# Optimization experiments

Hardware: AMD Instinct MI355X
Metric: run time of the kernel (lower is better)

Reference implementation:

```python
"""Two layers of a hybrid chunk-causal streaming-encoder trunk.

Each layer (sandwich RMSNorm around every sub-layer):
  h   = RMSNorm_pre(x)
  u   = h @ W_in                       single combined projection, columns split among head groups
  A   = chunked attention (own chunk + 8 previous chunks) with learned clipped relative-position bias
  Bc  = Conformer conv module (GLU -> causal depthwise conv w=31 -> LayerNorm -> swish)
  C   = chunkwise-recurrent multi-scale retention with swish output gate
  x   = x + RMSNorm_post(concat(A, Bc, C) @ W_out)
  x   = x + RMSNorm_post2(relu(RMSNorm_pre2(x) @ W_up)^2 @ W_down)

Input  x: (BATCH, SEQ, D_MODEL) float32; parameters stacked with a leading DEPTH axis.
Output:   (BATCH, SEQ, D_MODEL).
"""
import jax, jax.numpy as jnp
from jax import lax

D_MODEL = 1024
BATCH = 4
SEQ = 8192
DEPTH = 2

CHUNK = 64
HEAD_DIM = 64
ATT_HEADS = 6
ATT_WIDTH = ATT_HEADS * HEAD_DIM
ATT_LEFT_CHUNKS = 8
ATT_BAND = (ATT_LEFT_CHUNKS + 1) * CHUNK
REL_CLIP = 128
CONV_WIDTH = D_MODEL // 4
CONV_KERNEL = 31
RET_HEADS = 6
RET_WIDTH = RET_HEADS * HEAD_DIM
D_MIX = ATT_WIDTH + CONV_WIDTH + RET_WIDTH
D_IN = 3 * ATT_WIDTH + 2 * CONV_WIDTH + 4 * RET_WIDTH
SPLITS = (ATT_WIDTH, 2 * ATT_WIDTH, 3 * ATT_WIDTH,
          3 * ATT_WIDTH + 2 * CONV_WIDTH,
          3 * ATT_WIDTH + 2 * CONV_WIDTH + RET_WIDTH,
          3 * ATT_WIDTH + 2 * CONV_WIDTH + 2 * RET_WIDTH,
          3 * ATT_WIDTH + 2 * CONV_WIDTH + 3 * RET_WIDTH)
D_FF = 4 * D_MODEL
ROPE_BASE = 10000.0
EPS = 1e-6
NEG_INF = -1e30


def rms_norm(x, g):
    xf = x.astype(jnp.float32)
    y = xf * lax.rsqrt(jnp.mean(xf * xf, axis=-1, keepdims=True) + EPS)
    return (y * g.astype(jnp.float32)).astype(x.dtype)


def layer_norm(x):
    xf = x.astype(jnp.float32)
    mu = jnp.mean(xf, axis=-1, keepdims=True)
    var = jnp.mean(jnp.square(xf - mu), axis=-1, keepdims=True)
    return (xf - mu) * lax.rsqrt(var + EPS)


def chunk_attention(q, k, v, rel_bias):
    """q,k,v: (B,S,ATT_WIDTH); rel_bias: (ATT_HEADS, 2*REL_CLIP+1)."""
    b, s, _ = q.shape
    nc = s // CHUNK
    shp = (b, nc, CHUNK, ATT_HEADS, HEAD_DIM)
    q = q.reshape(shp) * (HEAD_DIM ** -0.5)
    k = k.reshape(shp)
    v = v.reshape(shp)
    pad = ((0, 0), (ATT_LEFT_CHUNKS, 0), (0, 0), (0, 0), (0, 0))
    kp, vp = jnp.pad(k, pad), jnp.pad(v, pad)
    band_idx = jnp.arange(nc)[:, None] + jnp.arange(ATT_LEFT_CHUNKS + 1)[None, :]
    kb = kp[:, band_idx].reshape(b, nc, ATT_BAND, ATT_HEADS, HEAD_DIM)
    vb = vp[:, band_idx].reshape(b, nc, ATT_BAND, ATT_HEADS, HEAD_DIM)
    scores = jnp.einsum('bnqhd,bnkhd->bnhqk', q, kb).astype(jnp.float32)
    qpos = jnp.arange(CHUNK)
    kpos = jnp.arange(ATT_BAND)
    rel = qpos[:, None] + ATT_LEFT_CHUNKS * CHUNK - kpos[None, :]
    rel_idx = jnp.clip(rel, -REL_CLIP, REL_CLIP) + REL_CLIP
    bias = rel_bias[:, rel_idx].astype(jnp.float32)
    key_chunk = jnp.arange(nc)[:, None] + (kpos // CHUNK)[None, :] - ATT_LEFT_CHUNKS
    valid = key_chunk >= 0
    scores = jnp.where(valid[None, :, None, None, :], scores + bias[None, None], NEG_INF)
    p = jax.nn.softmax(scores, axis=-1).astype(v.dtype)
    o = jnp.einsum('bnhqk,bnkhd->bnqhd', p, vb)
    return o.reshape(b, s, ATT_WIDTH)


def conv_module(u, conv_w, conv_b, ln_g, ln_b):
    """u: (B,S,2*CONV_WIDTH) -> (B,S,CONV_WIDTH). Final pointwise projection is W_out."""
    a, gate = jnp.split(u, 2, axis=-1)
    y = a * jax.nn.sigmoid(gate)
    y = jnp.pad(y, ((0, 0), (CONV_KERNEL - 1, 0), (0, 0)))
    y = lax.conv_general_dilated(y, conv_w[:, None, :], (1,), 'VALID',
                                 dimension_numbers=('NWC', 'WIO', 'NWC'),
                                 feature_group_count=CONV_WIDTH) + conv_b
    y = layer_norm(y) * ln_g.astype(jnp.float32) + ln_b.astype(jnp.float32)
    return jax.nn.silu(y).astype(u.dtype)


def rotary(x, pos):
    """x: (B,S,H,D); pos: (S,) float32."""
    half = HEAD_DIM // 2
    inv = 1.0 / (ROPE_BASE ** jnp.linspace(0.0, 1.0, half, dtype=jnp.float32))
    ang = pos[:, None] * inv[None, :]
    cos = jnp.cos(ang)[None, :, None, :]
    sin = jnp.sin(ang)[None, :, None, :]
    x1 = x[..., :half].astype(jnp.float32)
    x2 = x[..., half:].astype(jnp.float32)
    out = jnp.concatenate([x1 * cos - x2 * sin, x2 * cos + x1 * sin], axis=-1)
    return out.astype(x.dtype)


def retention(q, k, v, g):
    """Chunkwise-recurrent multi-scale retention. q,k,v,g: (B,S,RET_WIDTH)."""
    b, s, _ = q.shape
    nc = s // CHUNK
    dt = q.dtype
    pos = jnp.arange(s, dtype=jnp.float32)
    q = rotary(q.reshape(b, s, RET_HEADS, HEAD_DIM), pos)
    k = rotary(k.reshape(b, s, RET_HEADS, HEAD_DIM), pos) * (HEAD_DIM ** -0.5)
    shp = (b, nc, CHUNK, RET_HEADS, HEAD_DIM)
    qc, kc, vc = q.reshape(shp), k.reshape(shp), v.reshape(shp)
    log_g = jnp.log1p(-(2.0 ** (-5.0 - jnp.arange(RET_HEADS, dtype=jnp.float32))))
    idx = jnp.arange(CHUNK, dtype=jnp.float32)
    diff = idx[:, None] - idx[None, :]
    intra = jnp.where(diff >= 0, jnp.exp(jnp.maximum(diff, 0.0) * log_g[:, None, None]), 0.0)
    xi = jnp.exp((idx + 1.0)[None, :] * log_g[:, None]).astype(dt)
    zeta = jnp.exp((CHUNK - 1.0 - idx)[None, :] * log_g[:, None]).astype(dt)
    gamma_c = jnp.exp(CHUNK * log_g).astype(dt)
    sc = jnp.einsum('bnihd,bnjhd->bnhij', qc, kc) * intra.astype(dt)
    y_intra = jnp.einsum('bnhij,bnjhe->bnihe', sc, vc)
    kv = jnp.einsum('bnjhd,hj,bnjhe->nbhde', kc, zeta, vc)

    def step(state, kv_n):
        return state * gamma_c[None, :, None, None] + kv_n, state

    _, state_prev = lax.scan(step, jnp.zeros_like(kv[0]), kv)
    y_cross = jnp.einsum('bnihd,hi,nbhde->bnihe', qc, xi, state_prev)
    y = (y_intra + y_cross).reshape(b, s, RET_HEADS, HEAD_DIM)
    y = layer_norm(y).reshape(b, s, RET_WIDTH)
    return (jax.nn.silu(g.astype(jnp.float32)) * y).astype(dt)


def hybrid_layer(x, g_mix_pre, g_mix_post, g_mlp_pre, g_mlp_post, w_in, rel_bias,
                 conv_w, conv_b, conv_ln_g, conv_ln_b, w_out, w_up, w_down):
    h = rms_norm(x, g_mix_pre)
    u = h @ w_in
    aq, ak, av, cu, rq, rk, rv, rg = jnp.split(u, SPLITS, axis=-1)
    y_att = chunk_attention(aq, ak, av, rel_bias)
    y_conv = conv_module(cu, conv_w, conv_b, conv_ln_g, conv_ln_b)
    y_ret = retention(rq, rk, rv, rg)
    mix = jnp.concatenate([y_att, y_conv, y_ret], axis=-1) @ w_out
    x = x + rms_norm(mix, g_mix_post)
    h = rms_norm(x, g_mlp_pre)
    f = jnp.square(jax.nn.relu(h @ w_up)) @ w_down
    return x + rms_norm(f, g_mlp_post)


def setup_inputs(seed: int = 0) -> dict:
    key = jax.random.key(seed)
    ks = jax.random.split(key, 16)
    f32 = jnp.float32

    def nrm(k, shape, scale):
        return jax.random.normal(k, shape, f32) * scale

    def gain(k, shape):
        return 1.0 + nrm(k, shape, 0.02)

    return {
        "x": nrm(ks[0], (BATCH, SEQ, D_MODEL), 1.0),
        "norm_mix_pre": gain(ks[1], (DEPTH, D_MODEL)),
        "norm_mix_post": gain(ks[2], (DEPTH, D_MODEL)),
        "norm_mlp_pre": gain(ks[3], (DEPTH, D_MODEL)),
        "norm_mlp_post": gain(ks[4], (DEPTH, D_MODEL)),
        "w_in": nrm(ks[5], (DEPTH, D_MODEL, D_IN), D_MODEL ** -0.5),
        "attn_rel_bias": nrm(ks[6], (DEPTH, ATT_HEADS, 2 * REL_CLIP + 1), 0.5),
        "conv_w": nrm(ks[7], (DEPTH, CONV_KERNEL, CONV_WIDTH), CONV_KERNEL ** -0.5),
        "conv_b": nrm(ks[8], (DEPTH, CONV_WIDTH), 0.02),
        "conv_ln_g": gain(ks[9], (DEPTH, CONV_WIDTH)),
        "conv_ln_b": nrm(ks[10], (DEPTH, CONV_WIDTH), 0.02),
        "w_out": nrm(ks[11], (DEPTH, D_MIX, D_MODEL), D_MIX ** -0.5),
        "w_up": nrm(ks[12], (DEPTH, D_MODEL, D_FF), D_MODEL ** -0.5),
        "w_down": nrm(ks[13], (DEPTH, D_FF, D_MODEL), D_FF ** -0.5),
    }


def reference(x, norm_mix_pre, norm_mix_post, norm_mlp_pre, norm_mlp_post, w_in,
              attn_rel_bias, conv_w, conv_b, conv_ln_g, conv_ln_b, w_out, w_up, w_down):
    for l in range(DEPTH):
        x = hybrid_layer(x, norm_mix_pre[l], norm_mix_post[l], norm_mlp_pre[l], norm_mlp_post[l],
                         w_in[l], attn_rel_bias[l], conv_w[l], conv_b[l], conv_ln_g[l],
                         conv_ln_b[l], w_out[l], w_up[l], w_down[l])
    return x
```

## Files before the change

### kernel.hip

```cpp
#include <hip/hip_runtime.h>
#include <hip/hip_cooperative_groups.h>
#include <cstdio>
#include <cstdint>
#include <cmath>
namespace cg = cooperative_groups;
namespace pg8 {
#define PG8_LAS __attribute__((address_space(3)))
typedef unsigned short bf16_t;
typedef short bf16x8 __attribute__((ext_vector_type(8)));
typedef float f32x4 __attribute__((ext_vector_type(4)));
typedef unsigned u32x4 __attribute__((ext_vector_type(4)));
constexpr int BM = 256, BK = 64, HALF = 128, HTB = HALF * BK * 2  , STAGE_BYTES = 8 * HTB, NXCD = 8, WGM = 8;

__host__ __device__ __forceinline__ int lds_byte(int r, int c) { const int st = (r >> 4) * 2 + (c >> 5), rr = r & 15, cc = c & 31, ob = rr * 64 + cc * 2; return st * 1024 + (ob ^ (((ob >> 9) & 1) << 5)); }
__host__ __device__ __forceinline__ void stage_rc(int b, int& R, int& C) { const int st = b / 1024, sb = b % 1024, swz = sb ^ (((sb >> 9) & 1) << 5); R = (st >> 1) * 16 + swz / 64; C = (st & 1) * 32 + (swz % 64) / 2; }
__host__ __device__ __forceinline__ int perm32(int rho) { const int n = rho >> 4, i = rho & 15; return 8 * (i >> 2) + 4 * n + (i & 3); }

struct Unit { int pm, pn; };
struct Gemm { const bf16_t* A; const bf16_t* Bt; int M, N, K; };

struct StaticOrder {
    int nM, nN, nwg, G, c;
    __host__ __device__ void init(int M, int N, int G_, int c_) { nM = M / BM; nN = N / BM; nwg = nM * nN; G = G_; c = c_; }
    __host__ __device__ bool next(int i, Unit& u) const {
        const long L = (long)i * G + c; if (L >= nwg) return false;
        int wgid = (int)L; { const int q = nwg / NXCD, r = nwg % NXCD, xcd = wgid % NXCD, off = wgid / NXCD; wgid = (xcd < r ? xcd * (q + 1) : r * (q + 1) + (xcd - r) * q) + off; }
        const int nig = WGM * nN, gid = wgid / nig, fm = gid * WGM, gsz = (nM - fm) < WGM ? (nM - fm) : WGM;
        u.pm = fm + ((wgid % nig) % gsz); u.pn = (wgid % nig) / gsz; return true;
    }
    __device__ __forceinline__ void a_ready(const Unit&) const {}
    __device__ __forceinline__ void done(const Unit&) const {}
};


__device__ __forceinline__ unsigned cvt_pk_bf16(float lo, float hi) { unsigned r; asm volatile("v_cvt_pk_bf16_f32 %0, %1, %2" : "=v"(r) : "v"(lo), "v"(hi)); return r; }
struct EpiOut {
    static constexpr bool PERM = true, AFTER_DRAIN = false;
    bf16_t* O; int ldc; int act;
    const float* ct; const float* st; int rope_lo, rope_hi, rope_k, seq;
    __device__ __forceinline__ void operator()(const f32x4 (&acc)[2][2][4][2], const Unit& u, int wr, int wc, int fr, int fq) const {
        const int row0 = u.pm * BM + wr * 64 + fr; const int col0 = u.pn * BM + wc * 32 + 8 * fq;
#pragma unroll
        for (int ai = 0; ai < 2; ++ai)
#pragma unroll
            for (int m = 0; m < 4; ++m) { const int row = row0 + ai * HALF + m * 16; bf16_t* rowp = O + (size_t)row * ldc + col0;
#pragma unroll
                for (int bj = 0; bj < 2; ++bj) { f32x4 v0 = acc[ai][bj][m][0], v1 = acc[ai][bj][m][1];
                    if (act == 1) {
#pragma unroll
                        for (int e = 0; e < 4; ++e) { float a = fmaxf(v0[e], 0.f), b = fmaxf(v1[e], 0.f); v0[e] = a * a; v1[e] = b * b; } }
                    if (act == 2) { const int cb = u.pn * BM + wc * 32 + bj * HALF;
                        if (cb >= rope_lo && cb < rope_hi) { const int pos = row % seq, g = ((col0 + bj * HALF) & 63) >> 3;
                            const f32x4 c = *(const f32x4*)(ct + pos * 32 + 4 * g), sn = *(const f32x4*)(st + pos * 32 + 4 * g); const float sc = cb >= rope_k ? 0.125f : 1.f;
                            const f32x4 x1 = v0, x2 = v1; v0 = (x1 * c - x2 * sn) * sc; v1 = (x2 * c + x1 * sn) * sc; } }
                    u32x4 w; w.x = cvt_pk_bf16(v0[0], v0[1]); w.y = cvt_pk_bf16(v0[2], v0[3]); w.z = cvt_pk_bf16(v1[0], v1[1]); w.w = cvt_pk_bf16(v1[2], v1[3]);
                    *(u32x4*)(rowp + bj * HALF) = w; } }
    }
};

template <class Epi, class Sched, bool ALIGN_EPI = false, bool SP2 = false>
__device__ __forceinline__ void gemm_phase(PG8_LAS unsigned char* lds, const Gemm g, const Sched& S, const Epi& E) {
    const int tid = threadIdx.x, wid = __builtin_amdgcn_readfirstlane(tid >> 6), lane = tid & 63, wr = wid >> 2, wc = wid & 3, fr = lane & 15, fq = lane >> 4;
    const int K = g.K, nt = K / BK;
    unsigned voffA[2], voffB[2];
#pragma unroll
    for (int i = 0; i < 2; ++i) { int R, C; stage_rc(tid * 16 + i * 8192, R, C); const int Rb = Epi::PERM ? ((R & ~31) + perm32(R & 31)) : R;
        voffA[i] = (unsigned)(R * K + C) * 2u; voffB[i] = (unsigned)(Rb * K + C) * 2u; }
    const size_t kstep = (size_t)(BK * 2);
    const size_t hstep = (size_t)HALF * K * 2;
    const size_t tstep = 2 * hstep;
    const unsigned ldsw = (unsigned)wid * 1024u;
    const int aoff = lds_byte(wr * 64 + fr, fq * 8), boff = lds_byte(wc * 32 + fr, fq * 8);
#define PG8_SA(b, h) (((b) * 2 + (h)) * HTB)
#define PG8_SB(b, h) ((4 + (b) * 2 + (h)) * HTB)
#define PG8_STAGE(bufoff, gbase, voff) do { _Pragma("unroll") for (int _i = 0; _i < 2; ++_i) \
        __builtin_amdgcn_global_load_lds((const unsigned*)((const char*)(gbase) + (voff)[_i]), (PG8_LAS unsigned*)(lds + (bufoff) + ldsw + _i * 8192), 16, 0, 0); } while (0)
#define PG8_LDA(dst, b, h) do { _Pragma("unroll") for (int m = 0; m < 4; ++m) _Pragma("unroll") for (int k = 0; k < 2; ++k) dst[m][k] = *(const PG8_LAS bf16x8*)(lds + PG8_SA(b, h) + aoff + m * 2048 + k * 1024); } while (0)
#define PG8_LDB(dst, b, h) do { _Pragma("unroll") for (int n = 0; n < 2; ++n) _Pragma("unroll") for (int k = 0; k < 2; ++k) dst[n][k] = *(const PG8_LAS bf16x8*)(lds + PG8_SB(b, h) + boff + n * 2048 + k * 1024); } while (0)
#define PG8_MMA(ai, bj, At, Bt) do { __builtin_amdgcn_s_setprio(1); _Pragma("unroll") for (int m = 0; m < 4; ++m) _Pragma("unroll") for (int n = 0; n < 2; ++n) _Pragma("unroll") for (int k = 0; k < 2; ++k) \
        acc[ai][bj][m][n] = __builtin_amdgcn_mfma_f32_16x16x32_bf16(Bt[n][k], At[m][k], acc[ai][bj][m][n], 0, 0, 0); __builtin_amdgcn_s_setprio(0); } while (0)
#define PG8_WAIT_V(n) asm volatile("s_waitcnt vmcnt(" #n ")" ::: "memory")
#define PG8_WAIT_L(n) asm volatile("s_waitcnt lgkmcnt(" #n ")" ::: "memory")
#define PG8_BAR __builtin_amdgcn_s_barrier()
#define PG8_SCHED __builtin_amdgcn_sched_barrier(0)
    Unit cur, nxt; int ui = 0;
    if (!S.next(0, cur)) return;
    f32x4 acc[2][2][4][2];
#pragma unroll
    for (int a = 0; a < 2; ++a)
#pragma unroll
        for (int b = 0; b < 2; ++b)
#pragma unroll
            for (int m = 0; m < 4; ++m)
#pragma unroll
                for (int n = 0; n < 2; ++n) acc[a][b][m][n] = (f32x4){0.f, 0.f, 0.f, 0.f};
    bf16x8 At[4][2], B0[2][2], B1[2][2];
    const char* cA = (const char*)g.A + (size_t)cur.pm * tstep; const char* cB = (const char*)g.Bt + (size_t)cur.pn * tstep;
    S.a_ready(cur);
    if constexpr (SP2) {
        PG8_STAGE(PG8_SB(0, 0), cB, voffB); PG8_STAGE(PG8_SB(0, 1), cB + hstep, voffB); PG8_STAGE(PG8_SA(0, 0), cA, voffA); PG8_STAGE(PG8_SA(0, 1), cA + hstep, voffA);
// ... 40 lines not shown
            PG8_LDB(B1, 1, 1); PG8_STAGE(PG8_SB(1, 0), b3, voffB);
            PG8_BAR; PG8_WAIT_L(0); PG8_MMA(0, 1, At, B1); PG8_BAR;
            PG8_LDA(At, 1, 1); PG8_STAGE(PG8_SA(1, 0), a3, voffA);
            PG8_BAR; PG8_WAIT_L(0); PG8_MMA(1, 0, At, B0); PG8_BAR; PG8_SCHED;
            PG8_STAGE(PG8_SB(1, 1), b3 + hstep, voffB);
            PG8_WAIT_V(6); PG8_BAR; PG8_MMA(1, 1, At, B1); PG8_BAR;
            }
        }
        if constexpr (ALIGN_EPI) { if (wr == 0) PG8_BAR; }
        if constexpr (!Epi::AFTER_DRAIN) { E(acc, cur, wr, wc, fr, fq); S.done(cur); }
        if (!has_next) break;
#pragma unroll
        for (int a = 0; a < 2; ++a)
#pragma unroll
            for (int b = 0; b < 2; ++b)
#pragma unroll
                for (int m = 0; m < 4; ++m)
#pragma unroll
                    for (int n = 0; n < 2; ++n) acc[a][b][m][n] = (f32x4){0.f, 0.f, 0.f, 0.f};
        cur = nxt; cA = nA; cB = nB; ++ui;
        if constexpr (ALIGN_EPI) { if (wr == 1) PG8_BAR; }
    }
    PG8_WAIT_V(0);
    if constexpr (!ALIGN_EPI) { if (wr == 0) PG8_BAR; }
    PG8_BAR;
    if constexpr (Epi::AFTER_DRAIN) { E.fused(acc, cur, wr, wc, fr, fq, lds, wid, lane); S.done(cur); }
#undef PG8_SA
#undef PG8_SB
#undef PG8_STAGE
#undef PG8_LDA
#undef PG8_LDB
#undef PG8_MMA
#undef PG8_WAIT_V
#undef PG8_WAIT_L
#undef PG8_BAR
#undef PG8_SCHED
}
}

#define LAS __attribute__((address_space(3)))
typedef unsigned short bf16;
typedef short bf16x8 __attribute__((ext_vector_type(8)));
typedef float f32x4 __attribute__((ext_vector_type(4)));
typedef unsigned u32x4 __attribute__((ext_vector_type(4)));
typedef unsigned u32x2 __attribute__((ext_vector_type(2)));
constexpr int NWAVES = 8, NT = 512;
constexpr int BATCH = 4, SEQ = 8192, DM = 1024, M = BATCH * SEQ, DEPTH = 2;
constexpr int NC = SEQ / 64, AH = 6, RH = 6, CW = 256, CK = 31;
constexpr int DIN = 3200, DINP = 3328, DFF = 4096;
constexpr int U_AQ = 0, U_AK = 384, U_AV = 768, U_CA = 1152, U_CG = 1408, U_RQ = 1664, U_RK = 2048, U_RV = 2432, U_RG = 2816;
constexpr int Y_ATT = 0, Y_CONV = 384, Y_RET = 640;
constexpr float EPS = 1e-6f, LOG2E = 1.4426950408889634f;
constexpr size_t MiB = 1u << 20;
constexpr size_t WS_ROPE = 1 * MiB;
constexpr size_t WS_WIN = 4 * MiB;
constexpr size_t WS_WOUT = 17 * MiB;
constexpr size_t WS_WUP = 21 * MiB;
constexpr size_t WS_WDN = 37 * MiB;
constexpr size_t WS_H = 54 * MiB;
constexpr size_t WS_MIX = 118 * MiB;
constexpr size_t WS_KV = 118 * MiB;
constexpr size_t WS_ST = 182 * MiB;
constexpr size_t WS_U = 240 * MiB;
constexpr size_t WS_YMIX = 448 * MiB;
constexpr size_t WS_F1 = 240 * MiB;
constexpr size_t WS_END = 512 * MiB;
constexpr int LDS_BYTES = 147456;

__device__ __forceinline__ float bflo(unsigned w) { return __uint_as_float(w << 16); }
__device__ __forceinline__ float bfhi(unsigned w) { return __uint_as_float(w & 0xffff0000u); }
__device__ __forceinline__ unsigned pk2(float lo, float hi) { return pg8::cvt_pk_bf16(lo, hi); }
__device__ __forceinline__ float wave_sum(float v) {
#pragma unroll
    for (int o = 1; o < 64; o <<= 1) v += __shfl_xor(v, o);
    return v;
}
__device__ __forceinline__ float fexp2(float x) { return __builtin_amdgcn_exp2f(x); }
__device__ __forceinline__ float sigmoidf_(float x) { return __builtin_amdgcn_rcpf(1.f + fexp2(-x * LOG2E)); }
#define LDS_BARRIER() do { asm volatile("s_waitcnt lgkmcnt(0)" ::: "memory"); __builtin_amdgcn_s_barrier(); asm volatile("" ::: "memory"); } while (0)
#define MFMA16(a, b, c) __builtin_amdgcn_mfma_f32_16x16x32_bf16((a), (b), (c), 0, 0, 0)

struct Args {
    const float* x; const float* g_mix_pre; const float* g_mix_post; const float* g_mlp_pre; const float* g_mlp_post;
    const float* w_in; const float* rel_bias; const float* conv_w; const float* conv_b; const float* conv_ln_g; const float* conv_ln_b;
    const float* w_out; const float* w_up; const float* w_down;
    float* out; unsigned char* ws;
    int ph_lo, ph_hi;
};

template <bool ROPEPERM> __device__ __forceinline__ void transpose_item(const float* W, int K, int N, bf16* WT, LAS float* scr, int item, int lane) {
    const int nblk = N / 32, kb = item / nblk, nb = item % nblk, k0 = 64 * kb, n0 = 32 * nb;
#pragma unroll 8
    for (int i = 0; i < 32; ++i) { const int kk = 2 * i + (lane >> 5); scr[kk * 33 + (lane & 31)] = W[(size_t)(k0 + kk) * N + n0 + (lane & 31)]; }
    asm volatile("s_waitcnt lgkmcnt(0)" ::: "memory");
    const int c = lane & 7;
#pragma unroll
    for (int j = 0; j < 4; ++j) { const int n = (lane >> 3) + 8 * j; const LAS float* s = scr + (8 * c) * 33 + n;
        u32x4 o; o.x = pk2(s[0 * 33], s[1 * 33]); o.y = pk2(s[2 * 33], s[3 * 33]); o.z = pk2(s[4 * 33], s[5 * 33]); o.w = pk2(s[6 * 33], s[7 * 33]);
        int nr = n0 + n; if (ROPEPERM && nr >= U_RQ && nr < U_RV) { const int d = nr & 63; nr = (nr & ~63) + (d < 32 ? 8 * (d >> 2) + (d & 3) : 8 * ((d - 32) >> 2) + 4 + (d & 3)); }
        *(u32x4*)(WT + (size_t)nr * K + k0 + 8 * c) = o; }
    asm volatile("s_waitcnt lgkmcnt(0)" ::: "memory");
}
__device__ __forceinline__ void rms_row_to_bf16(const float* xrow, const float* g, bf16* orow, int lane) {
    const f32x4* xr = (const f32x4*)xrow + lane; const f32x4* gr = (const f32x4*)g + lane;
    f32x4 v[4]; float s = 0.f;
#pragma unroll
    for (int j = 0; j < 4; ++j) { v[j] = xr[64 * j]; s += (v[j].x * v[j].x + v[j].y * v[j].y) + (v[j].z * v[j].z + v[j].w * v[j].w); }
    const float r = rsqrtf(wave_sum(s) * (1.f / DM) + EPS);
    u32x2* o8 = (u32x2*)orow + lane;
#pragma unroll
    for (int j = 0; j < 4; ++j) { const f32x4 gg = gr[64 * j]; u32x2 w; w.x = pk2(v[j].x * r * gg.x, v[j].y * r * gg.y); w.y = pk2(v[j].z * r * gg.z, v[j].w * r * gg.w); o8[64 * j] = w; }
}
__device__ __forceinline__ void prologue(const Args& a, LAS unsigned char* lds, int gw, int NGW, int wave, int lane) {
    unsigned char* ws = a.ws;
    LAS float* scr = (LAS float*)(lds + wave * 16384);
    constexpr int I_IN = (DM / 64) * (DIN / 32), I_OUT = (DM / 64) * (DM / 32), I_UP = (DM / 64) * (DFF / 32), I_DN = (DFF / 64) * (DM / 32);
    constexpr int PER_L = I_IN + I_OUT + I_UP + I_DN;
    for (int it = gw; it < DEPTH * PER_L; it += NGW) {
        const int l = it / PER_L; int r = it % PER_L;
        if (r < I_IN) { transpose_item<true>(a.w_in + (size_t)l * DM * DIN, DM, DIN, (bf16*)(ws + WS_WIN) + (size_t)l * DINP * DM, scr, r, lane); continue; } r -= I_IN;
        if (r < I_OUT) { transpose_item<false>(a.w_out + (size_t)l * DM * DM, DM, DM, (bf16*)(ws + WS_WOUT) + (size_t)l * DM * DM, scr, r, lane); continue; } r -= I_OUT;
        if (r < I_UP) { transpose_item<false>(a.w_up + (size_t)l * DM * DFF, DM, DFF, (bf16*)(ws + WS_WUP) + (size_t)l * DFF * DM, scr, r, lane); continue; } r -= I_UP;
        transpose_item<false>(a.w_down + (size_t)l * DFF * DM, DFF, DM, (bf16*)(ws + WS_WDN) + (size_t)l * DM * DFF, scr, r, lane);
    }
    for (int i = gw * 64 + lane; i < DEPTH * 16384; i += NGW * 64) { const int l = i / 16384, r = i % 16384;
        ((u32x4*)((bf16*)(ws + WS_WIN) + ((size_t)l * DINP + DIN) * DM))[r] = (u32x4){0u, 0u, 0u, 0u}; }
    float* ct = (float*)(ws + WS_ROPE); float* st = ct + SEQ * 32;
    for (int i = gw * 64 + lane; i < SEQ * 32; i += NGW * 64) { const int s = i >> 5, k = i & 31;
        const float lin = (k == 31) ? 1.0f : (float)k * (1.0f / 31.0f); const float invf = 1.0f / exp2f(lin * 13.287712379549449f); const float ang = (float)s * invf; double t = (double)ang * 0.15915494309189535; t -= rint(t); const float tf = (float)t;
        ct[i] = __builtin_amdgcn_cosf(tf); st[i] = __builtin_amdgcn_sinf(tf); }
    for (int m = gw; m < M; m += NGW) rms_row_to_bf16(a.x + (size_t)m * DM, a.g_mix_pre, (bf16*)(ws + WS_H) + (size_t)m * DM, lane);
}

__device__ __forceinline__ void ephase(const float* xold, const bf16* y, const float* ga, const float* gb, float* xout, bf16* hout, int gw, int NGW, int lane) {
    for (int m = gw; m < M; m += NGW) {
        const f32x4* xr = (const f32x4*)(xold + (size_t)m * DM) + lane; const u32x2* yr = (const u32x2*)(y + (size_t)m * DM) + lane;
        f32x4 xv[4], yv[4]; float s = 0.f;
#pragma unroll
        for (int j = 0; j < 4; ++j) { xv[j] = xr[64 * j]; const u32x2 w = yr[64 * j]; yv[j] = (f32x4){bflo(w.x), bfhi(w.x), bflo(w.y), bfhi(w.y)};
            s += (yv[j].x * yv[j].x + yv[j].y * yv[j].y) + (yv[j].z * yv[j].z + yv[j].w * yv[j].w); }
        const float r1 = rsqrtf(wave_sum(s) * (1.f / DM) + EPS); float s2 = 0.f;
        f32x4* xo = (f32x4*)(xout + (size_t)m * DM) + lane;
#pragma unroll
        for (int j = 0; j < 4; ++j) { const f32x4 gg = ((const f32x4*)ga)[lane + 64 * j]; xv[j] = xv[j] + yv[j] * r1 * gg; xo[64 * j] = xv[j];
            s2 += (xv[j].x * xv[j].x + xv[j].y * xv[j].y) + (xv[j].z * xv[j].z + xv[j].w * xv[j].w); }
        if (gb) { const float r2 = rsqrtf(wave_sum(s2) * (1.f / DM) + EPS); u32x2* ho = (u32x2*)(hout + (size_t)m * DM) + lane;
#pragma unroll
            for (int j = 0; j < 4; ++j) { const f32x4 gg = ((const f32x4*)gb)[lane + 64 * j]; u32x2 w; w.x = pk2(xv[j].x * r2 * gg.x, xv[j].y * r2 * gg.y); w.y = pk2(xv[j].z * r2 * gg.z, xv[j].w * r2 * gg.w); ho[64 * j] = w; } }
    }
}

constexpr int VTS = 72;
__device__ __forceinline__ void scatter8(LAS bf16* T, int row0, int col, u32x4 v) {
    T[(row0 + 0) * VTS + col] = (bf16)(v.x & 0xffffu); T[(row0 + 1) * VTS + col] = (bf16)(v.x >> 16);
    T[(row0 + 2) * VTS + col] = (bf16)(v.y & 0xffffu); T[(row0 + 3) * VTS + col] = (bf16)(v.y >> 16);
    T[(row0 + 4) * VTS + col] = (bf16)(v.z & 0xffffu); T[(row0 + 5) * VTS + col] = (bf16)(v.z >> 16);
    T[(row0 + 6) * VTS + col] = (bf16)(v.w & 0xffffu); T[(row0 + 7) * VTS + col] = (bf16)(v.w >> 16);
}
__device__ __forceinline__ bf16x8 ld_tr_pair(const LAS bf16* T, int row, int col_lo, int col_hi) {
    const u32x2 lo = *(const LAS u32x2*)(T + row * VTS + col_lo), hi = *(const LAS u32x2*)(T + row * VTS + col_hi);
    const u32x4 w = (u32x4){lo.x, lo.y, hi.x, hi.y}; return __builtin_bit_cast(bf16x8, w);
}
__device__ __forceinline__ bf16x8 pack_p(const f32x4 a, const f32x4 b) {
    const u32x4 w = (u32x4){pk2(a[0], a[1]), pk2(a[2], a[3]), pk2(b[0], b[1]), pk2(b[2], b[3])}; return __builtin_bit_cast(bf16x8, w);
}
constexpr int KLS = 136;
__device__ __forceinline__ void attn_unit(LAS unsigned char* lds, const bf16* u, const float* relb, bf16* ymix, int b, int n, int hp, int tid, int wid, int lane) {
    const int fr = lane & 15, fq = lane >> 4;
    LAS bf16* Vt0 = (LAS bf16*)lds;
    LAS bf16* Kl0 = (LAS bf16*)(lds + 2 * 128 * VTS * 2);
    LAS float* bl = (LAS float*)(lds + 2 * 128 * VTS * 2 + 2 * 64 * KLS * 2);
    const int hl = wid >> 2, qg = wid & 3, head = 2 * hp + hl;
    const size_t tok_q = (size_t)b * SEQ + n * 64 + qg * 16 + fr;
    const int c0 = n >= 8 ? 0 : 8 - n;
    const int kkey = tid >> 3, kd0 = (tid & 7) * 16;
    const size_t ktok0 = (size_t)b * SEQ + (size_t)(n + c0 - 8) * 64;
    const bf16* vsrc = u + (ktok0 + lane) * DINP + U_AV + (2 * hp) * 64 + 16 * wid;
    const bf16* ksrc = u + (ktok0 + kkey) * DINP + U_AK + (2 * hp) * 64 + kd0;
    u32x4 v0 = *(const u32x4*)vsrc, v1 = *(const u32x4*)(vsrc + 8);
    u32x4 k0 = *(const u32x4*)ksrc, k1 = *(const u32x4*)(ksrc + 8);
    u32x4 v0n = v0, v1n = v1, k0n = k0, k1n = k1;
    if (c0 < 8) { vsrc += (size_t)64 * DINP; ksrc += (size_t)64 * DINP;
        v0n = *(const u32x4*)vsrc; v1n = *(const u32x4*)(vsrc + 8); k0n = *(const u32x4*)ksrc; k1n = *(const u32x4*)(ksrc + 8); }
    bf16x8 Qb[2];
#pragma unroll
    for (int ks = 0; ks < 2; ++ks) Qb[ks] = *(const bf16x8*)(u + tok_q * DINP + U_AQ + head * 64 + ks * 32 + 8 * fq);
    LDS_BARRIER();
    for (int i = tid; i < 2 * 257; i += NT) { const int h2 = i / 257, k = i % 257; bl[h2 * 260 + k] = relb[(2 * hp + h2) * 257 + k] * LOG2E; }
    float m_run = -1e30f, l_run = 0.f; f32x4 O[4];
#pragma unroll
    for (int dt = 0; dt < 4; ++dt) O[dt] = (f32x4){0.f, 0.f, 0.f, 0.f};
    for (int c = c0; c <= 8; ++c) {
        LAS bf16* Vt = Vt0 + (c & 1) * 128 * VTS; LAS bf16* Kl = Kl0 + (c & 1) * 64 * KLS;
        *(LAS u32x4*)(Kl + kkey * KLS + kd0) = k0; *(LAS u32x4*)(Kl + kkey * KLS + kd0 + 8) = k1;
        scatter8(Vt, 16 * wid, lane, v0); scatter8(Vt, 16 * wid + 8, lane, v1);
        v0 = v0n; v1 = v1n; k0 = k0n; k1 = k1n;
        if (c < 7) { vsrc += (size_t)64 * DINP; ksrc += (size_t)64 * DINP;
            v0n = *(const u32x4*)vsrc; v1n = *(const u32x4*)(vsrc + 8); k0n = *(const u32x4*)ksrc; k1n = *(const u32x4*)(ksrc + 8); }
        LDS_BARRIER();
        f32x4 st[4];
#pragma unroll
// ... 218 lines not shown
        sum = 0u; cnt = 0u; mine = 0u;
#pragma unroll
        for (unsigned j = 0; j < 16; ++j) { const unsigned c = xb_ld(&bar[XB_XCNT(j)]); sum += c; cnt += (c > 0u) ? 1u : 0u; mine = (j == x) ? c : mine; }
        if (sum == G) break;
        __builtin_amdgcn_s_sleep(1);
        if ((++sp & 255u) == 0u) { if (xb_ld(&bar[XB_TMO])) break; if (sp > XB_SPIN_CAP) { atomicAdd(&bar[XB_TMO], 1u); break; } }
    }
    nloc = mine > 0u ? mine : 1u; nx = cnt > 0u ? cnt : 1u;
}

__device__ __forceinline__ void xcd_barrier(const XcdBarrier& b) {
    asm volatile("s_waitcnt vmcnt(0)" ::: "memory");
    __syncthreads();
    if (threadIdx.x == 0) {
        unsigned* bar = b.bar;
        __builtin_amdgcn_s_waitcnt(0);
        unsigned nloc = b.st[0], nx = b.st[1];
        if (nloc == 0u) { xcd_barrier_complete(bar, b.x, nloc, nx); b.st[0] = nloc; b.st[1] = nx; }
        const unsigned old = xb_add(&bar[XB_XSUB(b.x)], 1u);
        const unsigned gen = old / nloc;
        if (old + 1u == (gen + 1u) * nloc) {
            __builtin_amdgcn_fence(__ATOMIC_RELEASE, "agent");
            asm volatile("s_waitcnt vmcnt(0)" ::: "memory");
            const unsigned og = xb_add(&bar[XB_TOP], 1u);
            const unsigned tg = og / nx;
            if (og + 1u == (tg + 1u) * nx) xb_add(&bar[XB_TOPGEN], 1u);
            else XB_SPIN(xb_ld(&bar[XB_TOPGEN]) == tg, bar);
            __builtin_amdgcn_fence(__ATOMIC_ACQUIRE, "agent");
            xb_add(&bar[XB_XGEN(b.x)], 1u);
            asm volatile("s_waitcnt vmcnt(0)" ::: "memory");
        } else {
            XB_SPIN(xb_ld(&bar[XB_XGEN(b.x)]) == gen, bar);
            __builtin_amdgcn_fence(__ATOMIC_ACQUIRE, "agent");
            asm volatile("s_waitcnt vmcnt(0)" ::: "memory");
        }
    }
    __syncthreads();
}

#ifndef PROBE
#define PROBE 0
#endif
#define REP(bit) for (int rep_ = 0; rep_ < ((PROBE & (bit)) ? 2 : 1); ++rep_)
constexpr int N_PHASES = 1 + 9 * DEPTH;
#define IN(k) (lo <= (k) && (k) < hi)
#ifdef NO_SYNC
#define SEAM(k) do { } while (0)
#else
#define SEAM(k) do { if (lo <= (k) && (k) + 1 < hi) { REP(32) { xcd_barrier(bar); } } } while (0)
#endif
template <int l> __device__ __forceinline__ void layer_phases(const Args& a, LAS unsigned char* lds, const XcdBarrier& bar, int lo, int hi, int tid, int lane, int wid, int G, int bx, int gw, int NGW) {
    unsigned char* ws = a.ws;
    bf16* Hb = (bf16*)(ws + WS_H); bf16* MIXb = (bf16*)(ws + WS_MIX); bf16* Ub = (bf16*)(ws + WS_U); bf16* YM = (bf16*)(ws + WS_YMIX); bf16* F1 = (bf16*)(ws + WS_F1);
    float* KV = (float*)(ws + WS_KV); bf16* STt = (bf16*)(ws + WS_ST);
    const float* ct = (const float*)(ws + WS_ROPE); const float* st = ct + SEQ * 32;
        const int pb = 1 + 9 * l;
        if (IN(pb + 0)) {
#ifndef NO_GEMM
            const pg8::Gemm g{Hb, (const bf16*)(ws + WS_WIN) + (size_t)l * DINP * DM, M, DINP, DM}; const pg8::EpiOut E{Ub, DINP, 2, ct, st, U_RQ, U_RV, U_RK, SEQ};
            pg8::StaticOrder S; S.init(M, DINP, G, bx);
            REP(128) pg8::gemm_phase<pg8::EpiOut, pg8::StaticOrder, true, true>(lds, g, S, E);
#endif
        }
        SEAM(pb + 0);
        if (IN(pb + 1)) {
#ifndef NO_RETKV
            for (int it = bx; it < 512; it += G) { REP(4) retkv_unit(lds, Ub, KV, it / NC, it % NC, tid, wid, lane); }
#endif
        }
        SEAM(pb + 1);
        if (IN(pb + 2)) {
            REP(8) scan_phase(KV, STt, bx, G, tid);
            const float* relb = a.rel_bias + (size_t)l * AH * 257;
            if ((G & 7) == 0) {
#ifndef NO_ATTN
                const int per_x = G >> 3, xx = bx & 7, cc = bx >> 3;
                for (int idx = cc; idx < 192; idx += per_x) { const int id = xx * 192 + idx; const int bh = id >> 7, n = id & 127;
                    REP(1) attn_unit(lds, Ub, relb, YM, bh / 3, n, bh % 3, tid, wid, lane); }
#endif
            } else {
                for (int it = bx; it < 1536; it += G) { const int hp = it % 3, bn = it / 3; attn_unit(lds, Ub, relb, YM, bn / NC, bn % NC, hp, tid, wid, lane); }
            }
#ifndef NO_CONV
            for (int it = bx; it < 512; it += G) { REP(2) conv_unit(lds, Ub, a.conv_w + (size_t)l * CK * CW, a.conv_b + l * CW, a.conv_ln_g + l * CW, a.conv_ln_b + l * CW, YM, it / NC, it % NC, tid, wid, lane); }
#endif
        }
        SEAM(pb + 2);
        if (IN(pb + 3)) {
#ifndef NO_RETOUT
            REP(16) for (int it = bx; it < 512; it += G) retout_unit(lds, Ub, STt, YM, it / NC, it % NC, tid, wid, lane);
#endif
        }
        SEAM(pb + 3);
        if (IN(pb + 4)) {
#ifndef NO_GEMM
            const pg8::Gemm g{YM, (const bf16*)(ws + WS_WOUT) + (size_t)l * DM * DM, M, DM, DM}; const pg8::EpiOut E{MIXb, DM, 0, nullptr, nullptr, 0, 0, 0, 1};
            pg8::StaticOrder S; S.init(M, DM, G, bx);
            REP(128) pg8::gemm_phase<pg8::EpiOut, pg8::StaticOrder, true, true>(lds, g, S, E);
#endif
        }
        SEAM(pb + 4);
        if (IN(pb + 5)) ephase(l == 0 ? a.x : a.out, MIXb, a.g_mix_post + l * DM, a.g_mlp_pre + l * DM, a.out, Hb, gw, NGW, lane);
        SEAM(pb + 5);
        if (IN(pb + 6)) {
#ifndef NO_GEMM
            const pg8::Gemm g{Hb, (const bf16*)(ws + WS_WUP) + (size_t)l * DFF * DM, M, DFF, DM}; const pg8::EpiOut E{F1, DFF, 1, nullptr, nullptr, 0, 0, 0, 1};
            pg8::StaticOrder S; S.init(M, DFF, G, bx);
            REP(128) pg8::gemm_phase<pg8::EpiOut, pg8::StaticOrder, true, true>(lds, g, S, E);
#endif
        }
        SEAM(pb + 6);
        if (IN(pb + 7)) {
#ifndef NO_GEMM
            const pg8::Gemm g{F1, (const bf16*)(ws + WS_WDN) + (size_t)l * DM * DFF, M, DM, DFF}; const pg8::EpiOut E{MIXb, DM, 0, nullptr, nullptr, 0, 0, 0, 1};
            pg8::StaticOrder S; S.init(M, DM, G, bx);
            REP(128) pg8::gemm_phase<pg8::EpiOut, pg8::StaticOrder, true, true>(lds, g, S, E);
#endif
        }
        SEAM(pb + 7);
        if (IN(pb + 8)) ephase(a.out, MIXb, a.g_mlp_post + l * DM, (l + 1 < DEPTH) ? a.g_mix_pre + (l + 1) * DM : nullptr, a.out, Hb, gw, NGW, lane);
        SEAM(pb + 8);
    }
__global__ void __launch_bounds__(NT, 2) fwd_kernel(Args a) {
    extern __shared__ __attribute__((aligned(16))) unsigned char lds_raw[];
    LAS unsigned char* lds = (LAS unsigned char*)lds_raw;
    const int tid = threadIdx.x, lane = tid & 63, wid = __builtin_amdgcn_readfirstlane(tid >> 6);
    const int G = gridDim.x, bx = blockIdx.x;
    const int gw = bx * NWAVES + wid, NGW = G * NWAVES;
    unsigned char* ws = a.ws;
    bf16* Hb = (bf16*)(ws + WS_H); bf16* MIXb = (bf16*)(ws + WS_MIX); bf16* Ub = (bf16*)(ws + WS_U); bf16* YM = (bf16*)(ws + WS_YMIX); bf16* F1 = (bf16*)(ws + WS_F1);
    float* KV = (float*)(ws + WS_KV); bf16* STt = (bf16*)(ws + WS_ST);
    const float* ct = (const float*)(ws + WS_ROPE); const float* st = ct + SEQ * 32;
    const int lo = a.ph_lo, hi = a.ph_hi;
    volatile LAS unsigned* stw = (volatile LAS unsigned*)(lds + 131072 + 64);
    unsigned* barw = (unsigned*)ws;
    if (tid < 2) stw[tid] = 0u;
    if (bx == 0) for (int i = tid; i < XCD_BAR_WORDS; i += NT) barw[i] = 0u;
    __syncthreads();
    if (IN(0)) REP(64) prologue(a, lds, gw, NGW, wid, lane);
    __syncthreads(); cg::this_grid().sync();
    const XcdBarrier bar = xcd_barrier_post(barw, stw);
    layer_phases<0>(a, lds, bar, lo, hi, tid, lane, wid, G, bx, gw, NGW);
    layer_phases<1>(a, lds, bar, lo, hi, tid, lane, wid, G, bx, gw, NGW);
}
#undef IN
#undef SEAM


#ifndef MULTI_LAUNCH
#define MULTI_LAUNCH 0
#endif
extern "C" void kernel_launch(void* const* d_in, const int* in_sizes, int n_in, void* d_out, int out_size, void* d_ws, size_t ws_size, hipStream_t stream) {
    static int grid = 0;
    if (grid == 0) {
        if (n_in != 14 || in_sizes[0] != M * DM || out_size != M * DM || ws_size < WS_END) { fprintf(stderr, "kernel_launch: unexpected shapes: n_in %d in0 %d out %d ws %zu\n", n_in, n_in > 0 ? in_sizes[0] : -1, out_size, ws_size); grid = -1; return; }
        int dev = 0, cus = 0, per_cu = 0;
        hipGetDevice(&dev); hipDeviceGetAttribute(&cus, hipDeviceAttributeMultiprocessorCount, dev);
        if (hipFuncSetAttribute((const void*)fwd_kernel, hipFuncAttributeMaxDynamicSharedMemorySize, LDS_BYTES) != hipSuccess) { fprintf(stderr, "kernel_launch: hipFuncSetAttribute failed\n"); grid = -1; return; }
        if (hipOccupancyMaxActiveBlocksPerMultiprocessor(&per_cu, (const void*)fwd_kernel, NT, LDS_BYTES) != hipSuccess || per_cu < 1) { fprintf(stderr, "kernel_launch: occupancy query says %d\n", per_cu); per_cu = 1; }
        (void)hipGetLastError();
        grid = cus * 1;
        fprintf(stderr, "kernel_launch: cus %d per_cu %d grid %d\n", cus, per_cu, grid);
    }
    if (grid < 0) return;
    Args a{};
    a.x = (const float*)d_in[0]; a.g_mix_pre = (const float*)d_in[1]; a.g_mix_post = (const float*)d_in[2]; a.g_mlp_pre = (const float*)d_in[3]; a.g_mlp_post = (const float*)d_in[4];
    a.w_in = (const float*)d_in[5]; a.rel_bias = (const float*)d_in[6]; a.conv_w = (const float*)d_in[7]; a.conv_b = (const float*)d_in[8]; a.conv_ln_g = (const float*)d_in[9]; a.conv_ln_b = (const float*)d_in[10];
    a.w_out = (const float*)d_in[11]; a.w_up = (const float*)d_in[12]; a.w_down = (const float*)d_in[13];
    a.out = (float*)d_out; a.ws = (unsigned char*)d_ws;
#if MULTI_LAUNCH
    for (int ph = 0; ph < N_PHASES; ++ph) { a.ph_lo = ph; a.ph_hi = ph + 1; hipLaunchKernelGGL(fwd_kernel, dim3(grid), dim3(NT), LDS_BYTES, stream, a); }
#else
    a.ph_lo = 0; a.ph_hi = N_PHASES;
    void* args[] = {&a};
    hipError_t e = hipLaunchCooperativeKernel((const void*)fwd_kernel, dim3(grid), dim3(NT), args, LDS_BYTES, stream);
    if (e != hipSuccess) fprintf(stderr, "cooperative launch failed: %s (grid %d)\n", hipGetErrorString(e), grid);
#endif
}
```

Before: 2.394 ms.

## Fold RMSNorm gains into weights and apply row scale in GEMM epilogue

```diff
diff --git a/kernel.hip b/kernel.hip
--- a/kernel.hip
+++ b/kernel.hip
@@ -38,14 +38,15 @@
     static constexpr bool PERM = true, AFTER_DRAIN = false;
     bf16_t* O; int ldc; int act;
     const float* ct; const float* st; int rope_lo, rope_hi, rope_k, seq;
+    const float* rs;
     __device__ __forceinline__ void operator()(const f32x4 (&acc)[2][2][4][2], const Unit& u, int wr, int wc, int fr, int fq) const {
         const int row0 = u.pm * BM + wr * 64 + fr; const int col0 = u.pn * BM + wc * 32 + 8 * fq;
 #pragma unroll
         for (int ai = 0; ai < 2; ++ai)
 #pragma unroll
-            for (int m = 0; m < 4; ++m) { const int row = row0 + ai * HALF + m * 16; bf16_t* rowp = O + (size_t)row * ldc + col0;
-#pragma unroll
-                for (int bj = 0; bj < 2; ++bj) { f32x4 v0 = acc[ai][bj][m][0], v1 = acc[ai][bj][m][1];
+            for (int m = 0; m < 4; ++m) { const int row = row0 + ai * HALF + m * 16; bf16_t* rowp = O + (size_t)row * ldc + col0; const float rsv = rs ? rs[row] : 1.f;
+#pragma unroll
+                for (int bj = 0; bj < 2; ++bj) { f32x4 v0 = acc[ai][bj][m][0] * rsv, v1 = acc[ai][bj][m][1] * rsv;
                     if (act == 1) {
 #pragma unroll
                         for (int e = 0; e < 4; ++e) { float a = fmaxf(v0[e], 0.f), b = fmaxf(v1[e], 0.f); v0[e] = a * a; v1[e] = b * b; } }
@@ -192,6 +193,7 @@
 constexpr int Y_ATT = 0, Y_CONV = 384, Y_RET = 640;
 constexpr float EPS = 1e-6f, LOG2E = 1.4426950408889634f;
 constexpr size_t MiB = 1u << 20;
+constexpr size_t WS_RS = 512 * 1024;
 constexpr size_t WS_ROPE = 1 * MiB;
 constexpr size_t WS_WIN = 4 * MiB;
 constexpr size_t WS_WOUT = 17 * MiB;
@@ -228,10 +230,10 @@
     int ph_lo, ph_hi;
 };
 
-template <bool ROPEPERM> __device__ __forceinline__ void transpose_item(const float* W, int K, int N, bf16* WT, LAS float* scr, int item, int lane) {
+template <bool ROPEPERM> __device__ __forceinline__ void transpose_item(const float* W, const float* gk, int K, int N, bf16* WT, LAS float* scr, int item, int lane) {
     const int nblk = N / 32, kb = item / nblk, nb = item % nblk, k0 = 64 * kb, n0 = 32 * nb;
 #pragma unroll 8
-    for (int i = 0; i < 32; ++i) { const int kk = 2 * i + (lane >> 5); scr[kk * 33 + (lane & 31)] = W[(size_t)(k0 + kk) * N + n0 + (lane & 31)]; }
+    for (int i = 0; i < 32; ++i) { const int kk = 2 * i + (lane >> 5); scr[kk * 33 + (lane & 31)] = W[(size_t)(k0 + kk) * N + n0 + (lane & 31)] * (gk ? gk[k0 + kk] : 1.f); }
     asm volatile("s_waitcnt lgkmcnt(0)" ::: "memory");
     const int c = lane & 7;
 #pragma unroll
@@ -241,15 +243,16 @@
         *(u32x4*)(WT + (size_t)nr * K + k0 + 8 * c) = o; }
     asm volatile("s_waitcnt lgkmcnt(0)" ::: "memory");
 }
-__device__ __forceinline__ void rms_row_to_bf16(const float* xrow, const float* g, bf16* orow, int lane) {
-    const f32x4* xr = (const f32x4*)xrow + lane; const f32x4* gr = (const f32x4*)g + lane;
-    f32x4 v[4]; float s = 0.f;
-#pragma unroll
-    for (int j = 0; j < 4; ++j) { v[j] = xr[64 * j]; s += (v[j].x * v[j].x + v[j].y * v[j].y) + (v[j].z * v[j].z + v[j].w * v[j].w); }
-    const float r = rsqrtf(wave_sum(s) * (1.f / DM) + EPS);
+__device__ __forceinline__ void row_to_bf16_rs(const float* xrow, bf16* orow, float* rs, int lane) {
+    const f32x4* xr = (const f32x4*)xrow + lane;
+    f32x4 v[4]; float sq = 0.f;
+#pragma unroll
+    for (int j = 0; j < 4; ++j) { v[j] = xr[64 * j]; sq += (v[j].x * v[j].x + v[j].y * v[j].y) + (v[j].z * v[j].z + v[j].w * v[j].w); }
+    const float r = rsqrtf(wave_sum(sq) * (1.f / DM) + EPS);
     u32x2* o8 = (u32x2*)orow + lane;
 #pragma unroll
-    for (int j = 0; j < 4; ++j) { const f32x4 gg = gr[64 * j]; u32x2 w; w.x = pk2(v[j].x * r * gg.x, v[j].y * r * gg.y); w.y = pk2(v[j].z * r * gg.z, v[j].w * r * gg.w); o8[64 * j] = w; }
+    for (int j = 0; j < 4; ++j) { u32x2 w; w.x = pk2(v[j].x, v[j].y); w.y = pk2(v[j].z, v[j].w); o8[64 * j] = w; }
+    if (lane == 0) *rs = r;
 }
 __device__ __forceinline__ void prologue(const Args& a, LAS unsigned char* lds, int gw, int NGW, int wave, int lane) {
     unsigned char* ws = a.ws;
@@ -258,10 +261,10 @@
     constexpr int PER_L = I_IN + I_OUT + I_UP + I_DN;
     for (int it = gw; it < DEPTH * PER_L; it += NGW) {
         const int l = it / PER_L; int r = it % PER_L;
-        if (r < I_IN) { transpose_item<true>(a.w_in + (size_t)l * DM * DIN, DM, DIN, (bf16*)(ws + WS_WIN) + (size_t)l * DINP * DM, scr, r, lane); continue; } r -= I_IN;
-        if (r < I_OUT) { transpose_item<false>(a.w_out + (size_t)l * DM * DM, DM, DM, (bf16*)(ws + WS_WOUT) + (size_t)l * DM * DM, scr, r, lane); continue; } r -= I_OUT;
-        if (r < I_UP) { transpose_item<false>(a.w_up + (size_t)l * DM * DFF, DM, DFF, (bf16*)(ws + WS_WUP) + (size_t)l * DFF * DM, scr, r, lane); continue; } r -= I_UP;
-        transpose_item<false>(a.w_down + (size_t)l * DFF * DM, DFF, DM, (bf16*)(ws + WS_WDN) + (size_t)l * DM * DFF, scr, r, lane);
+        if (r < I_IN) { transpose_item<true>(a.w_in + (size_t)l * DM * DIN, a.g_mix_pre + l * DM, DM, DIN, (bf16*)(ws + WS_WIN) + (size_t)l * DINP * DM, scr, r, lane); continue; } r -= I_IN;
+        if (r < I_OUT) { transpose_item<false>(a.w_out + (size_t)l * DM * DM, nullptr, DM, DM, (bf16*)(ws + WS_WOUT) + (size_t)l * DM * DM, scr, r, lane); continue; } r -= I_OUT;
+        if (r < I_UP) { transpose_item<false>(a.w_up + (size_t)l * DM * DFF, a.g_mlp_pre + l * DM, DM, DFF, (bf16*)(ws + WS_WUP) + (size_t)l * DFF * DM, scr, r, lane); continue; } r -= I_UP;
+        transpose_item<false>(a.w_down + (size_t)l * DFF * DM, nullptr, DFF, DM, (bf16*)(ws + WS_WDN) + (size_t)l * DM * DFF, scr, r, lane);
     }
     for (int i = gw * 64 + lane; i < DEPTH * 16384; i += NGW * 64) { const int l = i / 16384, r = i % 16384;
         ((u32x4*)((bf16*)(ws + WS_WIN) + ((size_t)l * DINP + DIN) * DM))[r] = (u32x4){0u, 0u, 0u, 0u}; }
@@ -269,24 +272,28 @@
     for (int i = gw * 64 + lane; i < SEQ * 32; i += NGW * 64) { const int s = i >> 5, k = i & 31;
         const float lin = (k == 31) ? 1.0f : (float)k * (1.0f / 31.0f); const float invf = 1.0f / exp2f(lin * 13.287712379549449f); const float ang = (float)s * invf; double t = (double)ang * 0.15915494309189535; t -= rint(t); const float tf = (float)t;
         ct[i] = __builtin_amdgcn_cosf(tf); st[i] = __builtin_amdgcn_sinf(tf); }
-    for (int m = gw; m < M; m += NGW) rms_row_to_bf16(a.x + (size_t)m * DM, a.g_mix_pre, (bf16*)(ws + WS_H) + (size_t)m * DM, lane);
-}
-
-__device__ __forceinline__ void ephase(const float* xold, const bf16* y, const float* ga, const float* gb, float* xout, bf16* hout, int gw, int NGW, int lane) {
+    for (int m = gw; m < M; m += NGW) row_to_bf16_rs(a.x + (size_t)m * DM, (bf16*)(ws + WS_H) + (size_t)m * DM, (float*)(ws + WS_RS) + m, lane);
+}
+
+__device__ __forceinline__ void ephase(const float* xf, bf16* xb, const bf16* y, const float* ga, float* fout, float* rs, int gw, int NGW, int lane) {
     for (int m = gw; m < M; m += NGW) {
-        const f32x4* xr = (const f32x4*)(xold + (size_t)m * DM) + lane; const u32x2* yr = (const u32x2*)(y + (size_t)m * DM) + lane;
-        f32x4 xv[4], yv[4]; float s = 0.f;
-#pragma unroll
-        for (int j = 0; j < 4; ++j) { xv[j] = xr[64 * j]; const u32x2 w = yr[64 * j]; yv[j] = (f32x4){bflo(w.x), bfhi(w.x), bflo(w.y), bfhi(w.y)};
-            s += (yv[j].x * yv[j].x + yv[j].y * yv[j].y) + (yv[j].z * yv[j].z + yv[j].w * yv[j].w); }
-        const float r1 = rsqrtf(wave_sum(s) * (1.f / DM) + EPS); float s2 = 0.f;
-        f32x4* xo = (f32x4*)(xout + (size_t)m * DM) + lane;
-#pragma unroll
-        for (int j = 0; j < 4; ++j) { const f32x4 gg = ((const f32x4*)ga)[lane + 64 * j]; xv[j] = xv[j] + yv[j] * r1 * gg; xo[64 * j] = xv[j];
+        const u32x2* yr = (const u32x2*)(y + (size_t)m * DM) + lane; u32x2* xbr = (u32x2*)(xb + (size_t)m * DM) + lane;
+        f32x4 xv[4], yv[4]; float sq = 0.f;
+#pragma unroll
+        for (int j = 0; j < 4; ++j) { const u32x2 w = yr[64 * j]; yv[j] = (f32x4){bflo(w.x), bfhi(w.x), bflo(w.y), bfhi(w.y)};
+            if (xf) xv[j] = ((const f32x4*)(xf + (size_t)m * DM) + lane)[64 * j]; else { const u32x2 xw = xbr[64 * j]; xv[j] = (f32x4){bflo(xw.x), bfhi(xw.x), bflo(xw.y), bfhi(xw.y)}; }
+            sq += (yv[j].x * yv[j].x + yv[j].y * yv[j].y) + (yv[j].z * yv[j].z + yv[j].w * yv[j].w); }
+        const float r1 = rsqrtf(wave_sum(sq) * (1.f / DM) + EPS); float s2 = 0.f;
+#pragma unroll
+        for (int j = 0; j < 4; ++j) { const f32x4 gg = ((const f32x4*)ga)[lane + 64 * j]; xv[j] = xv[j] + yv[j] * r1 * gg;
             s2 += (xv[j].x * xv[j].x + xv[j].y * xv[j].y) + (xv[j].z * xv[j].z + xv[j].w * xv[j].w); }
-        if (gb) { const float r2 = rsqrtf(wave_sum(s2) * (1.f / DM) + EPS); u32x2* ho = (u32x2*)(hout + (size_t)m * DM) + lane;
-#pragma unroll
-            for (int j = 0; j < 4; ++j) { const f32x4 gg = ((const f32x4*)gb)[lane + 64 * j]; u32x2 w; w.x = pk2(xv[j].x * r2 * gg.x, xv[j].y * r2 * gg.y); w.y = pk2(xv[j].z * r2 * gg.z, xv[j].w * r2 * gg.w); ho[64 * j] = w; } }
+        if (fout) { f32x4* xo = (f32x4*)(fout + (size_t)m * DM) + lane;
+#pragma unroll
+            for (int j = 0; j < 4; ++j) xo[64 * j] = xv[j];
+        } else {
+#pragma unroll
+            for (int j = 0; j < 4; ++j) { u32x2 w; w.x = pk2(xv[j].x, xv[j].y); w.y = pk2(xv[j].z, xv[j].w); xbr[64 * j] = w; }
+            const float r2 = rsqrtf(wave_sum(s2) * (1.f / DM) + EPS); if (lane == 0) rs[m] = r2; }
     }
 }
 
@@ -611,12 +618,12 @@
 template <int l> __device__ __forceinline__ void layer_phases(const Args& a, LAS unsigned char* lds, const XcdBarrier& bar, int lo, int hi, int tid, int lane, int wid, int G, int bx, int gw, int NGW) {
     unsigned char* ws = a.ws;
     bf16* Hb = (bf16*)(ws + WS_H); bf16* MIXb = (bf16*)(ws + WS_MIX); bf16* Ub = (bf16*)(ws + WS_U); bf16* YM = (bf16*)(ws + WS_YMIX); bf16* F1 = (bf16*)(ws + WS_F1);
-    float* KV = (float*)(ws + WS_KV); bf16* STt = (bf16*)(ws + WS_ST);
+    float* KV = (float*)(ws + WS_KV); bf16* STt = (bf16*)(ws + WS_ST); float* RS = (float*)(ws + WS_RS);
     const float* ct = (const float*)(ws + WS_ROPE); const float* st = ct + SEQ * 32;
         const int pb = 1 + 9 * l;
         if (IN(pb + 0)) {
 #ifndef NO_GEMM
-            const pg8::Gemm g{Hb, (const bf16*)(ws + WS_WIN) + (size_t)l * DINP * DM, M, DINP, DM}; const pg8::EpiOut E{Ub, DINP, 2, ct, st, U_RQ, U_RV, U_RK, SEQ};
+            const pg8::Gemm g{Hb, (const bf16*)(ws + WS_WIN) + (size_t)l * DINP * DM, M, DINP, DM}; const pg8::EpiOut E{Ub, DINP, 2, ct, st, U_RQ, U_RV, U_RK, SEQ, RS};
             pg8::StaticOrder S; S.init(M, DINP, G, bx);
             REP(128) pg8::gemm_phase<pg8::EpiOut, pg8::StaticOrder, true, true>(lds, g, S, E);
 #endif
@@ -653,31 +660,34 @@
         SEAM(pb + 3);
         if (IN(pb + 4)) {
 #ifndef NO_GEMM
-            const pg8::Gemm g{YM, (const bf16*)(ws + WS_WOUT) + (size_t)l * DM * DM, M, DM, DM}; const pg8::EpiOut E{MIXb, DM, 0, nullptr, nullptr, 0, 0, 0, 1};
+            const pg8::Gemm g{YM, (const bf16*)(ws + WS_WOUT) + (size_t)l * DM * DM, M, DM, DM}; const pg8::EpiOut E{MIXb, DM, 0, nullptr, nullptr, 0, 0, 0, 1, nullptr};
             pg8::StaticOrder S; S.init(M, DM, G, bx);
             REP(128) pg8::gemm_phase<pg8::EpiOut, pg8::StaticOrder, true, true>(lds, g, S, E);
 #endif
         }
         SEAM(pb + 4);
-        if (IN(pb + 5)) ephase(l == 0 ? a.x : a.out, MIXb, a.g_mix_post + l * DM, a.g_mlp_pre + l * DM, a.out, Hb, gw, NGW, lane);
+        if (IN(pb + 5)) ephase(l == 0 ? a.x : nullptr, Hb, MIXb, a.g_mix_post + l * DM, nullptr, RS, gw, NGW, lane);
         SEAM(pb + 5);
         if (IN(pb + 6)) {
 #ifndef NO_GEMM
-            const pg8::Gemm g{Hb, (const bf16*)(ws + WS_WUP) + (size_t)l * DFF * DM, M, DFF, DM}; const pg8::EpiOut E{F1, DFF, 1, nullptr, nullptr, 0, 0, 0, 1};
+            const pg8::Gemm g{Hb, (const bf16*)(ws + WS_WUP) + (size_t)l * DFF * DM, M, DFF, DM}; const pg8::EpiOut E{F1, DFF, 1, nullptr, nullptr, 0, 0, 0, 1, RS};
             pg8::StaticOrder S; S.init(M, DFF, G, bx);
             REP(128) pg8::gemm_phase<pg8::EpiOut, pg8::StaticOrder, true, true>(lds, g, S, E);
+#if (PROBE & 256)
+            pg8::gemm_phase<pg8::EpiOut, pg8::StaticOrder, true, true>(lds, g, S, E);
+#endif
 #endif
         }
         SEAM(pb + 6);
         if (IN(pb + 7)) {
 #ifndef NO_GEMM
-            const pg8::Gemm g{F1, (const bf16*)(ws + WS_WDN) + (size_t)l * DM * DFF, M, DM, DFF}; const pg8::EpiOut E{MIXb, DM, 0, nullptr, nullptr, 0, 0, 0, 1};
+            const pg8::Gemm g{F1, (const bf16*)(ws + WS_WDN) + (size_t)l * DM * DFF, M, DM, DFF}; const pg8::EpiOut E{MIXb, DM, 0, nullptr, nullptr, 0, 0, 0, 1, nullptr};
             pg8::StaticOrder S; S.init(M, DM, G, bx);
             REP(128) pg8::gemm_phase<pg8::EpiOut, pg8::StaticOrder, true, true>(lds, g, S, E);
 #endif
         }
         SEAM(pb + 7);
-        if (IN(pb + 8)) ephase(a.out, MIXb, a.g_mlp_post + l * DM, (l + 1 < DEPTH) ? a.g_mix_pre + (l + 1) * DM : nullptr, a.out, Hb, gw, NGW, lane);
+        if (IN(pb + 8)) ephase(nullptr, Hb, MIXb, a.g_mlp_post + l * DM, (l + 1 < DEPTH) ? nullptr : a.out, RS, gw, NGW, lane);
         SEAM(pb + 8);
     }
 __global__ void __launch_bounds__(NT, 2) fwd_kernel(Args a) {
@@ -694,11 +704,11 @@
     volatile LAS unsigned* stw = (volatile LAS unsigned*)(lds + 131072 + 64);
     unsigned* barw = (unsigned*)ws;
     if (tid < 2) stw[tid] = 0u;
-    if (bx == 0) for (int i = tid; i < XCD_BAR_WORDS; i += NT) barw[i] = 0u;
     __syncthreads();
+    const XcdBarrier bar = xcd_barrier_post(barw, stw);
+    if (hi > N_PHASES) { __syncthreads(); cg::this_grid().sync(); }
     if (IN(0)) REP(64) prologue(a, lds, gw, NGW, wid, lane);
-    __syncthreads(); cg::this_grid().sync();
-    const XcdBarrier bar = xcd_barrier_post(barw, stw);
+    SEAM(0);
     layer_phases<0>(a, lds, bar, lo, hi, tid, lane, wid, G, bx, gw, NGW);
     layer_phases<1>(a, lds, bar, lo, hi, tid, lane, wid, G, bx, gw, NGW);
 }
@@ -731,6 +741,7 @@
     for (int ph = 0; ph < N_PHASES; ++ph) { a.ph_lo = ph; a.ph_hi = ph + 1; hipLaunchKernelGGL(fwd_kernel, dim3(grid), dim3(NT), LDS_BYTES, stream, a); }
 #else
     a.ph_lo = 0; a.ph_hi = N_PHASES;
+    if (hipMemsetAsync(d_ws, 0, 16384, stream) != hipSuccess) { fprintf(stderr, "kernel_launch: memset of the barrier words failed\n"); return; }
     void* args[] = {&a};
     hipError_t e = hipLaunchCooperativeKernel((const void*)fwd_kernel, dim3(grid), dim3(NT), args, LDS_BYTES, stream);
     if (e != hipSuccess) fprintf(stderr, "cooperative launch failed: %s (grid %d)\n", hipGetErrorString(e), grid);
```

Result: faster. 2.257 ms (-5.7%).
